# Optimization experiments

Hardware: AMD Instinct MI355X
Metric: run time of the kernel (lower is better)

The kernel has to match this reference:

```python
"""One post-norm (DeepNorm) hybrid decoder layer with a gated parallel token-mixing sublayer and a squared-ReLU MLP.

Mixing sublayer (Griffin-style gated parallel merge):
  h = x (post-norm residual stream, already normalised by the previous layer's LayerNorm)
  proj = h @ w_in  -> columns split into: [dilated-attention q/k/v for 3 head groups | differential-attention q1,q2,k1,k2,v | two D-wide gate pre-activations]
  branch A: LongNet dilated causal sliding-window attention, head groups with (window, dilation) = (128,1),(512,4),(2048,16); keys gathered by stride;
            the groups' outputs for each head slot are combined with weights proportional to their softmax denominators; projected to D by w_proj_a
  branch B: causal differential attention (softmax(q1k1) - lambda*softmax(q2k2)) V, per-head RMSNorm, *(1-lambda_init); projected to D by w_proj_b
  both branches add a shared T5 relative-position bias (32 log buckets, one table for all heads of both mixers)
  merged = sigmoid(g_A)*y_A + sigmoid(g_B)*y_B ; mix = merged @ w_out
  x1 = LayerNorm(alpha*x + mix)
Channel sublayer: y = LayerNorm(alpha*x1 + relu(x1 @ w_mlp1)^2 @ w_mlp2)

Inputs: x (BATCH, SEQ, D_MODEL) float32 plus per-layer parameters (leading DEPTH axis) and the shared bias table.
Output: (BATCH, SEQ, D_MODEL).
"""
import math
import jax, jax.numpy as jnp
from jax import lax
import numpy as np

D_MODEL = 1024
BATCH = 4
SEQ = 8192
DEPTH = 1

HEAD_DIM = 64
DIL_PAIRS = ((128, 1), (512, 4), (2048, 16))
N_GROUPS = len(DIL_PAIRS)
H_A = 8
H_B = 8
DV_B = 2 * HEAD_DIM
D_FF = 4 * D_MODEL
NUM_BUCKETS = 32
T5_MAX_DISTANCE = 128
BLK = 128
LN_EPS = 1e-5
NEG_INF = -1e30
H_TOTAL = N_GROUPS * H_A + H_B
W_A_OUT = H_A * HEAD_DIM
W_B_OUT = H_B * DV_B
COLS_A = 3 * N_GROUPS * H_A * HEAD_DIM
COLS_B_QK = 4 * H_B * HEAD_DIM
COLS_B = COLS_B_QK + H_B * DV_B
COLS_GATE = 2 * D_MODEL
COLS_IN = COLS_A + COLS_B + COLS_GATE
DEEPNORM_ALPHA = (2.0 * DEPTH) ** 0.25
DEEPNORM_BETA = (8.0 * DEPTH) ** -0.25


def t5_bucket(dist):
    """Causal T5 bucketing of non-negative query-key token distances."""
    n = jnp.maximum(dist, 0)
    max_exact = NUM_BUCKETS // 2
    nf = jnp.maximum(n, 1).astype(jnp.float32)
    large = max_exact + (jnp.log(nf / max_exact) / math.log(T5_MAX_DISTANCE / max_exact)
                         * (NUM_BUCKETS - max_exact)).astype(jnp.int32)
    large = jnp.minimum(large, NUM_BUCKETS - 1)
    return jnp.where(n < max_exact, n, large)


def layer_norm(x, g, b):
    xf = x.astype(jnp.float32)
    mu = jnp.mean(xf, axis=-1, keepdims=True)
    var = jnp.mean(jnp.square(xf - mu), axis=-1, keepdims=True)
    return ((xf - mu) * lax.rsqrt(var + LN_EPS) * g + b).astype(x.dtype)


def rms_norm(x, g):
    xf = x.astype(jnp.float32)
    return xf * lax.rsqrt(jnp.mean(jnp.square(xf), axis=-1, keepdims=True) + LN_EPS) * g


def dilated_group_attention(q, k, v, bias_table, dil, n_steps):
    """Causal dilated sliding window: query t attends t, t-d, ..., t-n_steps*d.
    q,k,v: (B,S,H,dh); bias_table: (NUM_BUCKETS,H).
    Returns normalised outputs (B,S,H,dh) and log softmax denominators (B,S,H)."""
    B, S, H, dh = q.shape
    L = S // dil
    nb = -(-L // BLK)
    Lp = nb * BLK

    def to_blocks(t):
        t = t.reshape(B, L, dil, H, dh).transpose(0, 2, 1, 3, 4)
        t = jnp.pad(t, ((0, 0), (0, 0), (0, Lp - L), (0, 0), (0, 0)))
        return t.reshape(B, dil, nb, BLK, H, dh)

    def with_prev(t):
        prev = jnp.pad(t, ((0, 0), (0, 0), (1, 0), (0, 0), (0, 0), (0, 0)))[:, :, :-1]
        return jnp.concatenate([prev, t], axis=3)

    qb = to_blocks(q * (HEAD_DIM ** -0.5))
    kw = with_prev(to_blocks(k))
    vw = with_prev(to_blocks(v))
    s = jnp.einsum('brnqhd,brnkhd->brnhqk', qb, kw).astype(jnp.float32)

    qi = jnp.arange(BLK)[:, None]
    ki = jnp.arange(2 * BLK)[None, :]
    steps = BLK + qi - ki
    bias = bias_table[t5_bucket(steps * dil)].astype(jnp.float32).transpose(2, 0, 1)
    in_band = (steps >= 0) & (steps <= n_steps)
    first_ok = (jnp.arange(nb)[:, None, None] > 0) | (ki >= BLK)[None]
    valid = in_band[None] & first_ok
    s = jnp.where(valid[None, None, :, None], s + bias, NEG_INF)

    m = jnp.max(s, axis=-1, keepdims=True)
    p = jnp.exp(s - m)
    den = jnp.sum(p, axis=-1, keepdims=True)
    o = jnp.einsum('brnhqk,brnkhd->brnqhd', p, vw) / jnp.moveaxis(den, 3, 4)
    lse = jnp.moveaxis((m + jnp.log(den))[..., 0], 3, 4)

    o = o.reshape(B, dil, Lp, H, dh)[:, :, :L].transpose(0, 2, 1, 3, 4).reshape(B, S, H, dh)
    lse = lse.reshape(B, dil, Lp, H)[:, :, :L].transpose(0, 2, 1, 3).reshape(B, S, H)
    return o, lse


def diff_attention(q1, q2, k1, k2, v, bias_table, lam):
    """Causal differential attention swept over 128-query blocks.
    q*,k*: (B,S,H,dh); v: (B,S,H,2dh); bias_table: (NUM_BUCKETS,H); lam: scalar."""
    B, S, H, dh = q1.shape
    nb = S // BLK
    kpos = jnp.arange(S)
    scale = HEAD_DIM ** -0.5

    def block(n):
        qpos = n * BLK + jnp.arange(BLK)
        dist = qpos[:, None] - kpos[None, :]
        bias = bias_table[t5_bucket(dist)].astype(jnp.float32).transpose(2, 0, 1)
        causal = dist >= 0

        def attn_map(qf, kf):
            qb = lax.dynamic_slice_in_dim(qf, n * BLK, BLK, axis=1)
            s = jnp.einsum('bqhd,bkhd->bhqk', qb, kf).astype(jnp.float32) * scale + bias
            return jax.nn.softmax(jnp.where(causal, s, NEG_INF), axis=-1)

        a = attn_map(q1, k1) - lam * attn_map(q2, k2)
        return jnp.einsum('bhqk,bkhe->bqhe', a, v)

    out = lax.map(block, jnp.arange(nb))
    return out.transpose(1, 0, 2, 3, 4).reshape(B, S, H, DV_B)


def mixing_sublayer(h, w_in, b_gate, lq1, lk1, lq2, lk2, subln_g, rel_bias,
                    w_proj_a, w_proj_b, w_out, layer_idx):
    B, S, D = h.shape
    proj = h @ w_in

    pa = proj[..., :COLS_A].reshape(B, S, 3, N_GROUPS, H_A, HEAD_DIM)
    outs, lses = [], []
    for g, (win, dil) in enumerate(DIL_PAIRS):
        o, l = dilated_group_attention(pa[:, :, 0, g], pa[:, :, 1, g], pa[:, :, 2, g],
                                       rel_bias[:, g * H_A:(g + 1) * H_A], dil, win // dil)
        outs.append(o)
        lses.append(l)
    wts = jax.nn.softmax(jnp.stack(lses), axis=0)
    o_a = jnp.sum(wts[..., None] * jnp.stack(outs), axis=0)
    y_a = o_a.reshape(B, S, W_A_OUT).astype(h.dtype) @ w_proj_a

    pb = proj[..., COLS_A:COLS_A + COLS_B]
    qk = pb[..., :COLS_B_QK].reshape(B, S, 4, H_B, HEAD_DIM)
    v_b = pb[..., COLS_B_QK:].reshape(B, S, H_B, DV_B)
    lam_init = 0.8 - 0.6 * math.exp(-0.3 * layer_idx)
    lam = (jnp.exp(jnp.sum(lq1.astype(jnp.float32) * lk1.astype(jnp.float32)))
           - jnp.exp(jnp.sum(lq2.astype(jnp.float32) * lk2.astype(jnp.float32))) + lam_init)
    o_b = diff_attention(qk[:, :, 0], qk[:, :, 1], qk[:, :, 2], qk[:, :, 3], v_b,
                         rel_bias[:, N_GROUPS * H_A:], lam)
    o_b = rms_norm(o_b, subln_g) * (1.0 - lam_init)
    y_b = o_b.reshape(B, S, W_B_OUT).astype(h.dtype) @ w_proj_b

    gates = jax.nn.sigmoid(proj[..., COLS_A + COLS_B:] + b_gate).reshape(B, S, 2, D)
    return (gates[:, :, 0] * y_a + gates[:, :, 1] * y_b) @ w_out


def setup_inputs(seed: int = 0) -> dict:
    key = jax.random.key(seed)
    ks = jax.random.split(key, 20)
    nrm = jax.random.normal
    beta = DEEPNORM_BETA
    col_scale = np.ones((COLS_IN,), dtype=np.float32)
    col_scale[2 * N_GROUPS * H_A * HEAD_DIM:COLS_A] = beta
    col_scale[COLS_A + COLS_B_QK:COLS_A + COLS_B] = beta
    return {
        "x": nrm(ks[0], (BATCH, SEQ, D_MODEL), jnp.float32),
        "w_in": nrm(ks[1], (DEPTH, D_MODEL, COLS_IN), jnp.float32) * (D_MODEL ** -0.5) * jnp.asarray(col_scale),
        "b_gate": 0.1 * nrm(ks[2], (DEPTH, COLS_GATE), jnp.float32),
        "lambda_q1": 0.1 * nrm(ks[3], (DEPTH, HEAD_DIM), jnp.float32),
        "lambda_k1": 0.1 * nrm(ks[4], (DEPTH, HEAD_DIM), jnp.float32),
        "lambda_q2": 0.1 * nrm(ks[5], (DEPTH, HEAD_DIM), jnp.float32),
        "lambda_k2": 0.1 * nrm(ks[6], (DEPTH, HEAD_DIM), jnp.float32),
        "subln_g": 1.0 + 0.05 * nrm(ks[7], (DEPTH, DV_B), jnp.float32),
        "rel_bias": 0.1 * nrm(ks[8], (NUM_BUCKETS, H_TOTAL), jnp.float32),
        "w_proj_a": nrm(ks[9], (DEPTH, W_A_OUT, D_MODEL), jnp.float32) * beta * (W_A_OUT ** -0.5),
        "w_proj_b": nrm(ks[10], (DEPTH, W_B_OUT, D_MODEL), jnp.float32) * beta * (W_B_OUT ** -0.5),
        "w_out": nrm(ks[11], (DEPTH, D_MODEL, D_MODEL), jnp.float32) * beta * (D_MODEL ** -0.5),
        "ln1_g": 1.0 + 0.05 * nrm(ks[12], (DEPTH, D_MODEL), jnp.float32),
        "ln1_b": 0.02 * nrm(ks[13], (DEPTH, D_MODEL), jnp.float32),
        "ln2_g": 1.0 + 0.05 * nrm(ks[14], (DEPTH, D_MODEL), jnp.float32),
        "ln2_b": 0.02 * nrm(ks[15], (DEPTH, D_MODEL), jnp.float32),
        "w_mlp1": nrm(ks[16], (DEPTH, D_MODEL, D_FF), jnp.float32) * beta * (D_MODEL ** -0.5),
        "w_mlp2": nrm(ks[17], (DEPTH, D_FF, D_MODEL), jnp.float32) * beta * (D_FF ** -0.5),
    }


def reference(x, w_in, b_gate, lambda_q1, lambda_k1, lambda_q2, lambda_k2, subln_g, rel_bias,
              w_proj_a, w_proj_b, w_out, ln1_g, ln1_b, ln2_g, ln2_b, w_mlp1, w_mlp2):
    h = x
    for l in range(DEPTH):
        mix = mixing_sublayer(h, w_in[l], b_gate[l], lambda_q1[l], lambda_k1[l], lambda_q2[l],
                              lambda_k2[l], subln_g[l], rel_bias, w_proj_a[l], w_proj_b[l],
                              w_out[l], l)
        h = layer_norm(DEEPNORM_ALPHA * h + mix, ln1_g[l], ln1_b[l])
        ff = jnp.square(jax.nn.relu(h @ w_mlp1[l])) @ w_mlp2[l]
        h = layer_norm(DEEPNORM_ALPHA * h + ff, ln2_g[l], ln2_b[l])
    return h
```

## Files before the change

kernel.hip:

```cpp
#include <hip/hip_runtime.h>
#include <hip/hip_cooperative_groups.h>
#include <cstdio>
#include <cstdint>
namespace cg = cooperative_groups;
namespace pg8 {
#define PG8_LAS __attribute__((address_space(3)))
typedef unsigned short bf16_t;
typedef short bf16x8 __attribute__((ext_vector_type(8)));
typedef float f32x4 __attribute__((ext_vector_type(4)));
typedef unsigned u32x4 __attribute__((ext_vector_type(4)));
constexpr int BM = 256, BK = 64, HALF = 128, HTB = HALF * BK * 2  , STAGE_BYTES = 8 * HTB, NXCD = 8, WGM = 8;

__host__ __device__ __forceinline__ int lds_byte(int r, int c) { const int st = (r >> 4) * 2 + (c >> 5), rr = r & 15, cc = c & 31, ob = rr * 64 + cc * 2; return st * 1024 + (ob ^ (((ob >> 9) & 1) << 5)); }
__host__ __device__ __forceinline__ void stage_rc(int b, int& R, int& C) { const int st = b / 1024, sb = b % 1024, swz = sb ^ (((sb >> 9) & 1) << 5); R = (st >> 1) * 16 + swz / 64; C = (st & 1) * 32 + (swz % 64) / 2; }
__host__ __device__ __forceinline__ int perm32(int rho) { const int n = rho >> 4, i = rho & 15; return 8 * (i >> 2) + 4 * n + (i & 3); }

struct Unit { int pm, pn; };
struct Gemm { const bf16_t* A; const bf16_t* Bt; int M, N, K; };

struct StaticOrder {
    int nM, nN, nwg, G, c;
    __host__ __device__ void init(int M, int N, int G_, int c_) { nM = M / BM; nN = N / BM; nwg = nM * nN; G = G_; c = c_; }
    __host__ __device__ bool next(int i, Unit& u) const {
        const long L = (long)i * G + c; if (L >= nwg) return false;
// ... 452 lines not shown
  { float sacc=pB0[0]+pB0[1]; _Pragma("unroll") for(int r=2;r<16;++r)sacc+=pB0[r]; _Pragma("unroll") for(int r=0;r<16;++r)sacc+=pB1[r]; l_reg+=sacc;
    pw0=(u32x4){PKW(pB0,0),PKW(pB0,2),PKW(pB0,4),PKW(pB0,6)};pw1=(u32x4){PKW(pB0,8),PKW(pB0,10),PKW(pB0,12),PKW(pB0,14)};pw2=(u32x4){PKW(pB1,0),PKW(pB1,2),PKW(pB1,4),PKW(pB1,6)};pw3=(u32x4){PKW(pB1,8),PKW(pB1,10),PKW(pB1,12),PKW(pB1,14)};
    SBAR(); pv(o,vb0+sl_cur,PAF(0),PAF(1),PAF(2),PAF(3)); }
  #undef PKW
  #undef PAF
  #undef VFR
  #undef PIN
  #undef MX3
  #undef GAPA
  #undef GAPB
  #undef EX
  #undef VRD
  #undef KRD
  #undef STEP
  #undef ENDW
  {auto rr=__builtin_amdgcn_permlane32_swap(__float_as_uint(l_reg),__float_as_uint(l_reg),false,false);l_reg=__uint_as_float(rr[0])+__uint_as_float(rr[1]);}
  if(hi==0)wsf[32+r32]=l_reg;asm volatile("s_waitcnt lgkmcnt(0)":::"memory");
  float rli[16];
  #pragma unroll
  for(int r=0;r<16;++r)rli[r]=__builtin_amdgcn_rcpf(wsf[32+crow(r,hi)]);
  bf16*Ow=O+(long)(q0+wid*QBLK)*DM;
  { bf16*stg=(bf16*)(shm+LDS_OST)+wid*2048;
    #pragma unroll
    for(int r=0;r<16;++r){const int orow=crow(r,hi);
      #pragma unroll
      for(int d0=0;d0<2;++d0)stg[orow*64+d0*32+r32]=__float2bfloat16(o[d0][r]*rli[r]);}
    asm volatile("s_waitcnt lgkmcnt(0)":::"memory");
    #pragma unroll
    for(int i=0;i<4;++i){const int row=i*8+(lane>>3),ch=lane&7; const u32x4 v=*(const u32x4*)(stg+row*64+ch*8); ATTN_STORE16(Ow+(long)row*DM+ch*8,v);} }
  asm volatile("s_waitcnt lgkmcnt(0)\n\ts_barrier":::"memory");
  __builtin_amdgcn_sched_barrier(0);
  #undef DMA_K
  #undef DMA_V
  #undef CMASK
  #undef START
  #undef RESC
  #undef ROT
}
constexpr int ATTN_LDS_BYTES=LDS_BYTES;
#undef SBAR
#undef WAIT_BAR
}
constexpr int SEQ = 8192, DMODEL = 1024, M = 4 * SEQ, FF = 4096, COLS_A = 4608, COLS_B2 = 5120;
constexpr float LN_EPS = 1e-5f, LOG2E = 1.4426950408889634f;
constexpr float DN_ALPHA = 1.189207115002721f;
constexpr size_t MiB = 1u << 20;
constexpr size_t WS_WIN = 0, WS_WPA = 19 * MiB, WS_WPB = 20 * MiB, WS_WO = 22 * MiB, WS_W1 = 24 * MiB, WS_W2 = 32 * MiB;
constexpr size_t WS_R1 = 40 * MiB;
constexpr size_t WS_R2 = 328 * MiB;
constexpr size_t WS_OG = WS_R2, WS_LSE = WS_R2 + 96 * MiB;
constexpr size_t WS_XB = 427 * MiB;
constexpr size_t WS_OA = WS_R1, WS_QB = WS_R1 + 32 * MiB, WS_O1 = WS_R1 + 224 * MiB, WS_O2 = WS_R2;
constexpr size_t WS_OB = WS_R1 + 32 * MiB, WS_GATES = WS_R1 + 96 * MiB, WS_TMP = WS_R1 + 224 * MiB, WS_MERGED = WS_XB;
constexpr size_t WS_Z = WS_R1, WS_X1B = WS_XB, WS_H = WS_R1 + 128 * MiB, WS_END = 491 * MiB;
constexpr int RING_BYTES = 131072, LDS_BYTES = 147456;

#define GAS __attribute__((address_space(1)))
#define LAS __attribute__((address_space(3)))
typedef unsigned short bf16;
typedef unsigned v4u __attribute__((ext_vector_type(4)));
typedef unsigned v2u __attribute__((ext_vector_type(2)));
typedef float f32x4 __attribute__((ext_vector_type(4)));
typedef float f32x16 __attribute__((ext_vector_type(16)));
typedef short bf16x8 __attribute__((ext_vector_type(8)));
typedef short s16x4 __attribute__((ext_vector_type(4)));
#define LDS_WAIT() asm volatile("s_waitcnt lgkmcnt(0)" ::: "memory")
__device__ __forceinline__ unsigned f2bf(float f) { unsigned u = __builtin_bit_cast(unsigned, f); return (u + 0x7fffu + ((u >> 16) & 1u)) >> 16; }
__device__ __forceinline__ unsigned pk2(float lo, float hi) { return f2bf(lo) | (f2bf(hi) << 16); }
__device__ __forceinline__ float blo(unsigned w) { return __uint_as_float(w << 16); }
__device__ __forceinline__ float bhi(unsigned w) { return __uint_as_float(w & 0xffff0000u); }
__device__ __forceinline__ float wave_sum(float v) {
#pragma unroll
    for (int o = 1; o < 64; o <<= 1) v += __shfl_xor(v, o);
    return v;
}
__device__ __forceinline__ int t5_bucket(int n) {
    if (n < 16) return n;
    const float v = logf((float)n / 16.0f) / 2.0794415416798357f * 16.0f;
    int l = 16 + (int)v; return l > 31 ? 31 : l;
}
__device__ __forceinline__ void p0_transpose_item(const float* W, int K, int N, bf16* WT, LAS float* scr, int item, int lane) {
    const int nblk = N / 32, kb = item / nblk, nb = item % nblk, k0 = 64 * kb, n0 = 32 * nb;
#pragma unroll 8
    for (int i = 0; i < 32; ++i) { const int kk = 2 * i + (lane >> 5); scr[kk * 33 + (lane & 31)] = W[(size_t)(k0 + kk) * N + n0 + (lane & 31)]; }
    LDS_WAIT(); asm volatile("" ::: "memory");
    const int c = lane & 7;
#pragma unroll
    for (int j = 0; j < 4; ++j) { const int n = (lane >> 3) + 8 * j; const LAS float* s = scr + (8 * c) * 33 + n;
        v4u o; o.x = pk2(s[0 * 33], s[1 * 33]); o.y = pk2(s[2 * 33], s[3 * 33]); o.z = pk2(s[4 * 33], s[5 * 33]); o.w = pk2(s[6 * 33], s[7 * 33]);
        *(v4u*)(WT + (size_t)(n0 + n) * K + k0 + 8 * c) = o; }
    LDS_WAIT(); asm volatile("" ::: "memory");
}

namespace attn_a {
constexpr int KP = 144, LDS_KS = 0, LDS_VS = 384 * KP, LDS_TAB = 2 * 384 * KP;
typedef __attribute__((address_space(3))) const char* lds_cptr;
typedef short v4i16_t __attribute__((ext_vector_type(4)));
__device__ __forceinline__ s16x4 vtr(lds_cptr p) { return __builtin_bit_cast(s16x4, __builtin_amdgcn_ds_read_tr16_b64_v4i16((__attribute__((address_space(3))) v4i16_t*)p)); }
typedef float f32x2_t __attribute__((ext_vector_type(2))); typedef __bf16 bf16x2_t __attribute__((ext_vector_type(2)));
__device__ __forceinline__ unsigned cvtpk(float lo, float hi) { f32x2_t v = {lo, hi}; bf16x2_t b = __builtin_convertvector(v, bf16x2_t); return __builtin_bit_cast(unsigned, b); }
__device__ __forceinline__ void unit(int g, int h, int blk, const bf16* qa, const bf16* ka, const bf16* va, bf16* og, float* lse, const float* rel_bias, LAS unsigned char* lds) {
    const int tid = threadIdx.x, lane = tid & 63, r32 = lane & 31, hi = lane >> 5; const int wid = __builtin_amdgcn_readfirstlane(tid >> 6);
    const int sh = 2 * g, Lm1 = (SEQ >> sh) - 1, p0 = blk * 256;
    const bool first = ((p0 & Lm1) == 0);
    const size_t gofs = (size_t)g * ((size_t)M * 512);
    const bf16* kg = ka + gofs + h * 64; const bf16* vg = va + gofs + h * 64;
#pragma unroll
    for (int it = 0; it < 6; ++it) { const int idx = it * 512 + tid, row = idx >> 3, ch = idx & 7; const long prow = (long)p0 - 128 + row;
        v4u kv4 = {0u, 0u, 0u, 0u}, vv4 = {0u, 0u, 0u, 0u};
        if (!(first && row < 128)) { kv4 = *(const v4u*)(kg + prow * 512 + ch * 8); vv4 = *(const v4u*)(vg + prow * 512 + ch * 8); }
        *(LAS v4u*)(lds + LDS_KS + row * KP + ch * 16) = kv4; *(LAS v4u*)(lds + LDS_VS + row * KP + ch * 16) = vv4; }
    LAS float* tab = (LAS float*)(lds + LDS_TAB);
    if (tid < 129) tab[tid] = rel_bias[t5_bucket(tid << sh) * 32 + g * 8 + h] * LOG2E;
    bf16x8 qr[4];
    { const bf16* qrow = qa + gofs + (size_t)(p0 + wid * 32 + r32) * 512 + h * 64 + hi * 8;
#pragma unroll
      for (int d0 = 0; d0 < 4; ++d0) qr[d0] = *(const bf16x8*)(qrow + d0 * 16); }
    __syncthreads();
    f32x16 S[5];
    { const LAS unsigned char* kb = lds + LDS_KS + (wid * 32 + r32) * KP + hi * 16;
#pragma unroll
      for (int c = 0; c < 5; ++c) { f32x16 a = {};
#pragma unroll
          for (int d0 = 0; d0 < 4; ++d0) { const bf16x8 kf = *(const LAS bf16x8*)(kb + c * 32 * KP + d0 * 32); a = __builtin_amdgcn_mfma_f32_32x32x16_bf16(kf, qr[d0], a, 0, 0, 0); }
          S[c] = a; } }
    float mx = -1e30f;
#pragma unroll
    for (int c = 0; c < 5; ++c)
#pragma unroll
        for (int i = 0; i < 16; ++i) { const int cr = (i & 3) + 8 * (i >> 2) + 4 * hi; const int steps = r32 + 128 - 32 * c - cr;
            bool valid = (steps >= 0) && (steps <= 128); if (first) valid = valid && (wid * 32 + 32 * c + cr >= 128);
            const int si = steps < 0 ? 0 : (steps > 128 ? 128 : steps);
            const float v = valid ? S[c][i] + tab[si] : -1e30f; S[c][i] = v; mx = fmaxf(mx, v); }
    mx = fmaxf(mx, __shfl_xor(mx, 32));
    float l = 0.f;
#pragma unroll
    for (int c = 0; c < 5; ++c)
#pragma unroll
        for (int i = 0; i < 16; ++i) { const float p = __builtin_amdgcn_exp2f(S[c][i] - mx); S[c][i] = p; l += p; }
    l += __shfl_xor(l, 32);
    f32x16 O[2]; O[0] = f32x16{}; O[1] = f32x16{};
    { const lds_cptr vb = (lds_cptr)(lds + LDS_VS) + (wid * 32 + 4 * hi + ((lane & 15) >> 2)) * KP + ((lane >> 4) & 1) * 32 + (lane & 3) * 8;
#pragma unroll
      for (int c = 0; c < 5; ++c)
#pragma unroll
          for (int s = 0; s < 2; ++s) { v4u pw; pw.x = cvtpk(S[c][8 * s], S[c][8 * s + 1]); pw.y = cvtpk(S[c][8 * s + 2], S[c][8 * s + 3]); pw.z = cvtpk(S[c][8 * s + 4], S[c][8 * s + 5]); pw.w = cvtpk(S[c][8 * s + 6], S[c][8 * s + 7]);
              const bf16x8 pk = __builtin_bit_cast(bf16x8, pw);
#pragma unroll
              for (int db = 0; db < 2; ++db) { const s16x4 lo = vtr(vb + (c * 32 + 16 * s) * KP + db * 64), h4 = vtr(vb + (c * 32 + 16 * s + 8) * KP + db * 64);
                  const bf16x8 vf = (bf16x8){lo[0], lo[1], lo[2], lo[3], h4[0], h4[1], h4[2], h4[3]};
                  O[db] = __builtin_amdgcn_mfma_f32_32x32x16_bf16(vf, pk, O[db], 0, 0, 0); } } }
    const float rl = 1.0f / l;
    const int p = p0 + wid * 32 + r32, bb = p >> 13, pp = p & 8191, rr = pp >> (13 - sh), ii = pp & Lm1; const int tok = (bb << 13) + (ii << sh) + rr;
    bf16* orow = og + gofs + (size_t)tok * 512 + h * 64 + 4 * hi;
#pragma unroll
    for (int db = 0; db < 2; ++db)
#pragma unroll
        for (int k4 = 0; k4 < 4; ++k4) { v2u w; w.x = cvtpk(O[db][4 * k4] * rl, O[db][4 * k4 + 1] * rl); w.y = cvtpk(O[db][4 * k4 + 2] * rl, O[db][4 * k4 + 3] * rl);
            *(v2u*)(orow + 32 * db + 8 * k4) = w; }
    if (hi == 0) lse[(size_t)g * ((size_t)M * 8) + (size_t)tok * 8 + h] = mx + __builtin_amdgcn_logf(l);
    __syncthreads();
}
}
namespace attn_b2 {
constexpr int KBUF = 8192, VBUF = 16384, NKS = 4, NVS = 5, L_K = 0, L_V = NKS * KBUF, L_END = NKS * KBUF + NVS * VBUF;
typedef __attribute__((address_space(3))) const char* lds_cptr;
using attn_a::vtr; using attn_a::cvtpk;
__device__ __forceinline__ void glds16(const void* gsrc, unsigned lds_dst) { unsigned keep;
    asm volatile("s_mov_b32 %0, m0\n\ts_mov_b32 m0, %2\n\ts_nop 0\n\tglobal_load_lds_dwordx4 %1, off\n\ts_mov_b32 m0, %0" : "=&s"(keep) : "v"(gsrc), "s"(lds_dst) : "memory"); }
template <int THR> __device__ __forceinline__ void unit(int qb, const bf16* Q, const bf16* K, const bf16* V, bf16* O, attn_body::lds_fptr tab, LAS unsigned char* lds) {
    const int tid = threadIdx.x, lane = tid & 63, r32 = lane & 31, hi = lane >> 5; const int wid = __builtin_amdgcn_readfirstlane(tid >> 6);
    const int q0 = qb * 256, NT = 4 * qb + 4, qrel = wid * 32 + r32;
    const unsigned lds0 = (unsigned)(uintptr_t)lds;
    const int krow = 8 * wid + (lane >> 3), kc = (lane & 7) ^ ((krow >> 1) & 7);
    const bf16* ksrc = K + krow * 64 + kc * 8;
    const int vrow0 = 8 * wid + (lane >> 4), vrow1 = vrow0 + 4, vc0 = (lane & 15) ^ ((vrow0 & 3) << 2), vc1 = (lane & 15) ^ ((vrow1 & 3) << 2);
    const bf16* vsrc0 = V + vrow0 * 128 + vc0 * 8; const bf16* vsrc1 = V + vrow1 * 128 + vc1 * 8;
    const unsigned kdst = lds0 + L_K + wid * 1024, vdst = lds0 + L_V + wid * 2048;
#define B2_DMA(tile, ks, vs) do { const int tt_ = (tile) < NT ? (tile) : NT - 1; \
        glds16(ksrc + (size_t)tt_ * 4096, (unsigned)__builtin_amdgcn_readfirstlane(kdst + (ks) * KBUF)); \
        glds16(vsrc0 + (size_t)tt_ * 8192, (unsigned)__builtin_amdgcn_readfirstlane(vdst + (vs) * VBUF)); \
        glds16(vsrc1 + (size_t)tt_ * 8192, (unsigned)__builtin_amdgcn_readfirstlane(vdst + (vs) * VBUF + 1024)); } while (0)
#define B2_WAITBAR(n) asm volatile("s_waitcnt vmcnt(" #n ") lgkmcnt(0)\n\ts_barrier" ::: "memory")
    B2_DMA(0, 0, 0); B2_DMA(1, 1, 1); B2_DMA(2, 2, 2);
    bf16x8 qr[4];
    { const bf16* qrow = Q + (size_t)(q0 + qrel) * 64 + hi * 8;
#pragma unroll
      for (int d0 = 0; d0 < 4; ++d0) qr[d0] = *(const bf16x8*)(qrow + d0 * 16); }
    asm volatile("s_waitcnt vmcnt(0)" ::: "memory");
    B2_WAITBAR(0);
    float m = 0.f, l = 0.f;
    f32x16 negm = f32x16{};
    f32x16 Oa[4]; Oa[0] = f32x16{}; Oa[1] = f32x16{}; Oa[2] = f32x16{}; Oa[3] = f32x16{};
    bf16x8 pk[4];
    const int sw = (r32 >> 1) & 7;
    int aK[4];
#pragma unroll
    for (int d0 = 0; d0 < 4; ++d0) aK[d0] = L_K + r32 * 128 + (((2 * d0 + hi) ^ sw) << 4);
    const int q4 = (lane & 15) >> 2, blk = (lane >> 4) & 1, p = lane & 3;
    int aV[4];
#pragma unroll
    for (int db = 0; db < 4; ++db) aV[db] = L_V + (4 * hi + q4) * 256 + ((((db ^ q4) << 2) + blk * 2 + (p >> 1)) << 4) + (p & 1) * 8;
// ... 11 lines not shown
        { const int k3 = (ks + 3) & 3; int v3 = vs + 3; v3 = v3 >= NVS ? v3 - NVS : v3; B2_DMA((t) + 3, k3, v3); } \
        f32x16 p0 = negm, p1 = negm; \
_Pragma("unroll") \
        for (int d0 = 0; d0 < 4; ++d0) { const bf16x8 kf0 = *(const LAS bf16x8*)(lds + aK[d0] + ks * KBUF), kf1 = *(const LAS bf16x8*)(lds + aK[d0] + ks * KBUF + 4096); \
            p0 = __builtin_amdgcn_mfma_f32_32x32x16_bf16(kf0, qr[d0], p0, 0, 0, 0); p1 = __builtin_amdgcn_mfma_f32_32x32x16_bf16(kf1, qr[d0], p1, 0, 0, 0); } \
        if ((t) >= NT - 6) attn_body::bmask(p0, p1, (t) - (NT - 4), qrel, hi, tab); \
        float ra = MX3(p0[0], p0[1], p1[0]), rb = MX3(p0[2], p0[3], p1[1]); ra = MX3(ra, p1[2], p1[3]); \
_Pragma("unroll") \
        for (int i = 4; i < 16; i += 4) { ra = MX3(ra, p0[i], p0[i + 1]); rb = MX3(rb, p0[i + 2], p0[i + 3]); ra = MX3(ra, p1[i], p1[i + 1]); rb = MX3(rb, p1[i + 2], p1[i + 3]); } \
        float rm = fmaxf(ra, rb); rm = fmaxf(rm, __shfl_xor(rm, 32)); \
        const bool resc = !(HASPREV) || __any(rm > (float)THR); \
        float al = 1.f; \
        if (resc) { const float dl = (HASPREV) ? fmaxf(rm, 0.f) : rm; m += dl; if (HASPREV) { al = __builtin_amdgcn_exp2f(-dl); l *= al; } \
_Pragma("unroll") \
            for (int i = 0; i < 16; ++i) { p0[i] -= dl; p1[i] -= dl; negm[i] = -m; } } \
        float sum = 0.f; \
_Pragma("unroll") \
        for (int i = 0; i < 16; ++i) { p0[i] = __builtin_amdgcn_exp2f(p0[i]); p1[i] = __builtin_amdgcn_exp2f(p1[i]); sum += p0[i] + p1[i]; } \
        l += sum; \
        if (HASPREV) { const int vp_ = vs == 0 ? NVS - 1 : vs - 1; B2_PV(vp_); } \
        if (resc) { \
_Pragma("unroll") \
            for (int db = 0; db < 4; ++db) \
_Pragma("unroll") \
                for (int i = 0; i < 16; ++i) Oa[db][i] *= al; } \
_Pragma("unroll") \
        for (int s = 0; s < 2; ++s) { v4u w0, w1; \
            w0.x = cvtpk(p0[8 * s], p0[8 * s + 1]); w0.y = cvtpk(p0[8 * s + 2], p0[8 * s + 3]); w0.z = cvtpk(p0[8 * s + 4], p0[8 * s + 5]); w0.w = cvtpk(p0[8 * s + 6], p0[8 * s + 7]); \
            w1.x = cvtpk(p1[8 * s], p1[8 * s + 1]); w1.y = cvtpk(p1[8 * s + 2], p1[8 * s + 3]); w1.z = cvtpk(p1[8 * s + 4], p1[8 * s + 5]); w1.w = cvtpk(p1[8 * s + 6], p1[8 * s + 7]); \
            pk[s] = __builtin_bit_cast(bf16x8, w0); pk[2 + s] = __builtin_bit_cast(bf16x8, w1); } \
        ks = (ks + 1) & 3; vs = vs + 1 == NVS ? 0 : vs + 1; \
        B2_WAITBAR(6); \
    } while (0)
    B2_STEP(0, false);
    for (int t = 1; t < NT; ++t) B2_STEP(t, true);
    { const int vp_ = vs == 0 ? NVS - 1 : vs - 1; B2_PV(vp_); }
#undef B2_STEP
#undef MX3
#undef B2_PV
#undef B2_DMA
    l += __shfl_xor(l, 32);
    const float rl = 1.0f / l;
    bf16* orow = O + (size_t)(q0 + qrel) * 1024 + 4 * hi;
#pragma unroll
    for (int db = 0; db < 4; ++db)
#pragma unroll
        for (int k4 = 0; k4 < 4; ++k4) { v2u w; w.x = cvtpk(Oa[db][4 * k4] * rl, Oa[db][4 * k4 + 1] * rl); w.y = cvtpk(Oa[db][4 * k4 + 2] * rl, Oa[db][4 * k4 + 3] * rl);
            *(v2u*)(orow + 32 * db + 8 * k4) = w; }
    B2_WAITBAR(0);
#undef B2_WAITBAR
}
}

constexpr int NPHASE = 12;
#ifndef MK_N_LAUNCHES
#define MK_N_LAUNCHES 1
#endif
struct Args { const float* in[18]; float* out; unsigned char* ws; int ph_lo, ph_hi; };
__device__ __forceinline__ void ln_rows(const float* zin, float* fout, bf16* bout, const float* gam, const float* bet, int gw, int ngw, int lane) {
    f32x4 gv[4], bv[4];
#pragma unroll
    for (int j = 0; j < 4; ++j) { gv[j] = *(const f32x4*)(gam + 4 * (64 * j + lane)); bv[j] = *(const f32x4*)(bet + 4 * (64 * j + lane)); }
    for (int m = gw; m < M; m += ngw) {
        const f32x4* xr = (const f32x4*)(zin + (size_t)m * 1024) + lane;
        f32x4 v[4]; float s = 0.f;
#pragma unroll
        for (int j = 0; j < 4; ++j) { v[j] = xr[64 * j]; s += (v[j].x + v[j].y) + (v[j].z + v[j].w); }
        const float mean = wave_sum(s) * (1.f / 1024.f); float s2 = 0.f;
#pragma unroll
        for (int j = 0; j < 4; ++j) { v[j] = v[j] - mean; s2 += (v[j].x * v[j].x + v[j].y * v[j].y) + (v[j].z * v[j].z + v[j].w * v[j].w); }
        const float rstd = 1.f / sqrtf(wave_sum(s2) * (1.f / 1024.f) + LN_EPS);
        f32x4* fo = (f32x4*)(fout + (size_t)m * 1024) + lane;
#pragma unroll
        for (int j = 0; j < 4; ++j) { v[j] = v[j] * rstd * gv[j] + bv[j]; fo[64 * j] = v[j]; }
        if (bout) { v2u* bo = (v2u*)(bout + (size_t)m * 1024) + lane;
#pragma unroll
            for (int j = 0; j < 4; ++j) { v2u w; w.x = pk2(v[j].x, v[j].y); w.y = pk2(v[j].z, v[j].w); bo[64 * j] = w; } }
    }
}

__global__ void __launch_bounds__(512, 2) fwd_mega(Args args) {
    extern __shared__ __attribute__((aligned(16))) unsigned char lds[];
    cg::grid_group grid = cg::this_grid();
    LAS unsigned char* L = (LAS unsigned char*)lds;
#define TIDS const int tid = threadIdx.x, lane = tid & 63, wave = __builtin_amdgcn_readfirstlane(tid >> 6); (void)tid; (void)lane; (void)wave
#define GRIDV const int G = gridDim.x, bx = blockIdx.x, vcu = (bx & 7) * (G >> 3) + (bx >> 3); (void)vcu
#define WSP(name, off) bf16* name = (bf16*)(args.ws + (off))
#define IN(k) (args.ph_lo <= (k) && (k) < args.ph_hi)
#define SEAM(k) do { if (IN(k) && IN((k) + 1)) { asm volatile("s_waitcnt vmcnt(0) lgkmcnt(0)" ::: "memory"); grid.sync(); __builtin_amdgcn_fence(__ATOMIC_ACQUIRE, "agent"); asm volatile("s_waitcnt vmcnt(0)" ::: "memory"); } } while (0)

    if (IN(0)) {
        TIDS; GRIDV; const int gw = vcu * 8 + wave, ngw = G * 8; const float* x = args.in[0];
        WSP(WinT, WS_WIN); WSP(WpaT, WS_WPA); WSP(WpbT, WS_WPB); WSP(WoT, WS_WO); WSP(W1T, WS_W1); WSP(W2T, WS_W2); WSP(XB, WS_XB);
        LAS float* scr = (LAS float*)(L + wave * 16384);
        constexpr int I_IN = 16 * 304, I_PA = 8 * 32, I_PB = 16 * 32, I_O = 16 * 32, I_1 = 16 * 128, I_2 = 64 * 32;
        constexpr int NITEMS = I_IN + I_PA + I_PB + I_O + I_1 + I_2;
        for (int it = gw; it < NITEMS; it += ngw) {
            int r = it;
            if (r < I_IN) { p0_transpose_item(args.in[1], 1024, 9728, WinT, scr, r, lane); continue; } r -= I_IN;
            if (r < I_PA) { p0_transpose_item(args.in[9], 512, 1024, WpaT, scr, r, lane); continue; } r -= I_PA;
            if (r < I_PB) { p0_transpose_item(args.in[10], 1024, 1024, WpbT, scr, r, lane); continue; } r -= I_PB;
            if (r < I_O) { p0_transpose_item(args.in[11], 1024, 1024, WoT, scr, r, lane); continue; } r -= I_O;
            if (r < I_1) { p0_transpose_item(args.in[16], 1024, 4096, W1T, scr, r, lane); continue; } r -= I_1;
            p0_transpose_item(args.in[17], 4096, 1024, W2T, scr, r, lane);
        }
        for (int m = gw; m < M; m += ngw) {
            const f32x4* xr = (const f32x4*)(x + (size_t)m * 1024) + lane; v2u* bo = (v2u*)(XB + (size_t)m * 1024) + lane;
#pragma unroll
            for (int j = 0; j < 4; ++j) { const f32x4 v = xr[64 * j]; v2u w; w.x = pk2(v.x, v.y); w.y = pk2(v.z, v.w); bo[64 * j] = w; }
        }
    }
    SEAM(0);
    if (IN(1)) {
        GRIDV; WSP(XB, WS_XB); WSP(WinT, WS_WIN); WSP(QA, WS_R1);
        pg8::Gemm g{XB, WinT, M, COLS_A, 1024}; pg8::StaticOrder S; S.init(M, COLS_A, G, bx);
        pg8::EpiA E{QA};
        pg8::gemm_phase<pg8::EpiA, pg8::StaticOrder, true, true>(L, g, S, E);
    }
    SEAM(1);
    if (IN(2)) {
        GRIDV; WSP(QA, WS_R1); WSP(OG, WS_OG); float* LSE = (float*)(args.ws + WS_LSE);
        const bf16* KA = QA + (size_t)3 * M * 512; const bf16* VA = KA + (size_t)3 * M * 512;
        for (int u = vcu; u < 3072; u += G) attn_a::unit(u >> 10, (u >> 7) & 7, u & 127, QA, KA, VA, OG, LSE, args.in[8], L);
    }
    SEAM(2);
    if (IN(3)) {
        { TIDS; GRIDV; const int gw = vcu * 8 + wave, ngw = G * 8; WSP(OG, WS_OG); const float* LSE = (const float*)(args.ws + WS_LSE); WSP(OA, WS_OA);
          for (int m = gw; m < M; m += ngw) {
            { const int hh = lane >> 3; float l0 = LSE[(size_t)m * 8 + hh], l1 = LSE[(size_t)M * 8 + (size_t)m * 8 + hh], l2 = LSE[(size_t)2 * M * 8 + (size_t)m * 8 + hh];
              const float mx = fmaxf(l0, fmaxf(l1, l2)); float w0 = exp2f(l0 - mx), w1 = exp2f(l1 - mx), w2 = exp2f(l2 - mx); const float rs = 1.f / (w0 + w1 + w2); w0 *= rs; w1 *= rs; w2 *= rs;
              const v4u a = *(const v4u*)(OG + (size_t)m * 512 + lane * 8), b = *(const v4u*)(OG + (size_t)M * 512 + (size_t)m * 512 + lane * 8), c = *(const v4u*)(OG + (size_t)2 * M * 512 + (size_t)m * 512 + lane * 8);
              v4u o;
              o.x = pk2(w0 * blo(a.x) + w1 * blo(b.x) + w2 * blo(c.x), w0 * bhi(a.x) + w1 * bhi(b.x) + w2 * bhi(c.x));
              o.y = pk2(w0 * blo(a.y) + w1 * blo(b.y) + w2 * blo(c.y), w0 * bhi(a.y) + w1 * bhi(b.y) + w2 * bhi(c.y));
              o.z = pk2(w0 * blo(a.z) + w1 * blo(b.z) + w2 * blo(c.z), w0 * bhi(a.z) + w1 * bhi(b.z) + w2 * bhi(c.z));
              o.w = pk2(w0 * blo(a.w) + w1 * blo(b.w) + w2 * blo(c.w), w0 * bhi(a.w) + w1 * bhi(b.w) + w2 * bhi(c.w));
              *(v4u*)(OA + (size_t)m * 512 + lane * 8) = o; }
          } }
        GRIDV; WSP(XB, WS_XB); WSP(WinT, WS_WIN); WSP(QB, WS_QB);
        pg8::Gemm g{XB, WinT + (size_t)COLS_A * 1024, M, 3072, 1024}; pg8::StaticOrder S; S.init(M, 3072, G, bx);
        pg8::EpiB E{QB};
        pg8::gemm_phase<pg8::EpiB, pg8::StaticOrder, true, true>(L, g, S, E);
// ... 49 lines not shown
        pg8::gemm_phase<pg8::EpiSig, pg8::StaticOrder, true, true>(L, g, S, E);
    }
    SEAM(5);
    if (IN(6)) {
        GRIDV; WSP(OA, WS_OA); WSP(OB, WS_OB); WSP(WpaT, WS_WPA); WSP(WpbT, WS_WPB); WSP(TMP, WS_TMP); WSP(MERGED, WS_MERGED); WSP(GATES, WS_GATES);
        { pg8::Gemm g{OA, WpaT, M, 1024, 512}; pg8::StaticOrder S; S.init(M, 1024, G, bx);
          pg8::EpiGate<false> E{GATES, nullptr, TMP};
          pg8::gemm_phase<pg8::EpiGate<false>, pg8::StaticOrder, true, true>(L, g, S, E); }
        { pg8::Gemm g{OB, WpbT, M, 1024, 1024}; pg8::StaticOrder S; S.init(M, 1024, G, bx);
          pg8::EpiGate<true> E{GATES + 1024, TMP, MERGED};
          pg8::gemm_phase<pg8::EpiGate<true>, pg8::StaticOrder, true, true>(L, g, S, E); }
    }
    SEAM(6);
    if (IN(7)) {
        GRIDV; WSP(MERGED, WS_MERGED); WSP(WoT, WS_WO); const float* x = args.in[0]; float* Z = (float*)(args.ws + WS_Z);
        pg8::Gemm g{MERGED, WoT, M, 1024, 1024}; pg8::StaticOrder S; S.init(M, 1024, G, bx);
        pg8::EpiZ E{x, Z, DN_ALPHA};
        pg8::gemm_phase<pg8::EpiZ, pg8::StaticOrder, true, true>(L, g, S, E);
    }
    SEAM(7);
    if (IN(8)) { TIDS; GRIDV; WSP(X1B, WS_X1B); float* Z = (float*)(args.ws + WS_Z); ln_rows(Z, Z, X1B, args.in[12], args.in[13], vcu * 8 + wave, G * 8, lane); }
    SEAM(8);
    if (IN(9)) {
        GRIDV; WSP(X1B, WS_X1B); WSP(W1T, WS_W1); WSP(HB, WS_H);
        pg8::Gemm g{X1B, W1T, M, FF, 1024}; pg8::StaticOrder S; S.init(M, FF, G, bx);
        pg8::EpiRelu2 E{HB};
        pg8::gemm_phase<pg8::EpiRelu2, pg8::StaticOrder, true, true>(L, g, S, E);
    }
    SEAM(9);
    if (IN(10)) {
        GRIDV; WSP(HB, WS_H); WSP(W2T, WS_W2);
        pg8::Gemm g{HB, W2T, M, 1024, FF}; pg8::StaticOrder S; S.init(M, 1024, G, bx);
        float* Z = (float*)(args.ws + WS_Z); pg8::EpiZ E{Z, Z, DN_ALPHA};
        pg8::gemm_phase<pg8::EpiZ, pg8::StaticOrder, true, true>(L, g, S, E);
    }
    SEAM(10);
    if (IN(11)) { TIDS; GRIDV; const float* Z = (const float*)(args.ws + WS_Z); ln_rows(Z, args.out, nullptr, args.in[14], args.in[15], vcu * 8 + wave, G * 8, lane); }
#undef IN
#undef SEAM
}

extern "C" void kernel_launch(void* const* d_in, const int* in_sizes, int n_in, void* d_out, int out_size, void* d_ws, size_t ws_size, hipStream_t stream) {
    static int grid = 0;
    if (grid == 0) {
        if (n_in != 18 || in_sizes[0] != M * DMODEL || out_size != M * DMODEL || ws_size < WS_END) { fprintf(stderr, "kernel_launch: unexpected shapes (n_in %d, x %d, out %d, ws %zu)\n", n_in, n_in > 0 ? in_sizes[0] : -1, out_size, ws_size); grid = -1; return; }
        int dev = 0, cus = 0, per_cu = 0;
        hipGetDevice(&dev); hipDeviceGetAttribute(&cus, hipDeviceAttributeMultiprocessorCount, dev);
        if (hipFuncSetAttribute((const void*)fwd_mega, hipFuncAttributeMaxDynamicSharedMemorySize, LDS_BYTES) != hipSuccess) { fprintf(stderr, "kernel_launch: hipFuncSetAttribute failed\n"); grid = -1; return; }
        if (hipOccupancyMaxActiveBlocksPerMultiprocessor(&per_cu, (const void*)fwd_mega, 512, LDS_BYTES) != hipSuccess || per_cu < 1) { fprintf(stderr, "kernel_launch: occupancy query says %d\n", per_cu); per_cu = 1; }
        (void)hipGetLastError();
        grid = cus * 1;
    }
    if (grid < 0) return;
    Args a{};
    for (int i = 0; i < 18; ++i) a.in[i] = (const float*)d_in[i];
    a.out = (float*)d_out; a.ws = (unsigned char*)d_ws;
    constexpr int NL = MK_N_LAUNCHES;
    for (int li = 0; li < NL; ++li) {
        a.ph_lo = (NL == 1) ? 0 : li; a.ph_hi = (NL == 1) ? NPHASE : li + 1;
        void* kargs[] = {&a};
        const hipError_t e = hipLaunchCooperativeKernel((const void*)fwd_mega, dim3(grid), dim3(512), kargs, LDS_BYTES, stream);
        if (e != hipSuccess) { fprintf(stderr, "kernel_launch: cooperative launch %d failed: %s (grid %d)\n", li, hipGetErrorString(e), grid); break; }
    }
}
```

Measured before the change: 3.073 ms.

## Replace grid syncs with hierarchical XCD barrier, pad V LDS rows, batch LayerNorm rows

Swaps the cooperative grid.sync at most phase seams for a custom two-level barrier. Blocks first gather per XCD, then one leader per XCD meets at a global counter held in zero-initialised workspace words. This is meant to cut cross-die atomic traffic at each seam, at the price of a memset per launch, spin-timeout fallbacks and a subtle correctness risk. It also gives the dilated-attention V tile its own LDS row pitch to change bank behaviour for the transposed reads. The LayerNorm row loop now processes two rows per iteration to raise memory-level parallelism.

```diff
diff --git a/kernel.hip b/kernel.hip
--- a/kernel.hip
+++ b/kernel.hip
@@ -528,7 +528,7 @@
 constexpr size_t WS_XB = 427 * MiB;
 constexpr size_t WS_OA = WS_R1, WS_QB = WS_R1 + 32 * MiB, WS_O1 = WS_R1 + 224 * MiB, WS_O2 = WS_R2;
 constexpr size_t WS_OB = WS_R1 + 32 * MiB, WS_GATES = WS_R1 + 96 * MiB, WS_TMP = WS_R1 + 224 * MiB, WS_MERGED = WS_XB;
-constexpr size_t WS_Z = WS_R1, WS_X1B = WS_XB, WS_H = WS_R1 + 128 * MiB, WS_END = 491 * MiB;
+constexpr size_t WS_Z = WS_R1, WS_X1B = WS_XB, WS_H = WS_R1 + 128 * MiB, WS_CTL = 496 * MiB, CTL_BYTES = 16384, WS_END = 497 * MiB;
 constexpr int RING_BYTES = 131072, LDS_BYTES = 147456;
 
 #define GAS __attribute__((address_space(1)))
@@ -569,7 +569,7 @@
 }
 
 namespace attn_a {
-constexpr int KP = 144, LDS_KS = 0, LDS_VS = 384 * KP, LDS_TAB = 2 * 384 * KP;
+constexpr int KP = 144, VP = 192, LDS_KS = 0, LDS_VS = 384 * KP, LDS_TAB = 384 * KP + 384 * VP;
 typedef __attribute__((address_space(3))) const char* lds_cptr;
 typedef short v4i16_t __attribute__((ext_vector_type(4)));
 __device__ __forceinline__ s16x4 vtr(lds_cptr p) { return __builtin_bit_cast(s16x4, __builtin_amdgcn_ds_read_tr16_b64_v4i16((__attribute__((address_space(3))) v4i16_t*)p)); }
@@ -585,7 +585,7 @@
     for (int it = 0; it < 6; ++it) { const int idx = it * 512 + tid, row = idx >> 3, ch = idx & 7; const long prow = (long)p0 - 128 + row;
         v4u kv4 = {0u, 0u, 0u, 0u}, vv4 = {0u, 0u, 0u, 0u};
         if (!(first && row < 128)) { kv4 = *(const v4u*)(kg + prow * 512 + ch * 8); vv4 = *(const v4u*)(vg + prow * 512 + ch * 8); }
-        *(LAS v4u*)(lds + LDS_KS + row * KP + ch * 16) = kv4; *(LAS v4u*)(lds + LDS_VS + row * KP + ch * 16) = vv4; }
+        *(LAS v4u*)(lds + LDS_KS + row * KP + ch * 16) = kv4; *(LAS v4u*)(lds + LDS_VS + row * VP + ch * 16) = vv4; }
     LAS float* tab = (LAS float*)(lds + LDS_TAB);
     if (tid < 129) tab[tid] = rel_bias[t5_bucket(tid << sh) * 32 + g * 8 + h] * LOG2E;
     bf16x8 qr[4];
@@ -616,14 +616,14 @@
         for (int i = 0; i < 16; ++i) { const float p = __builtin_amdgcn_exp2f(S[c][i] - mx); S[c][i] = p; l += p; }
     l += __shfl_xor(l, 32);
     f32x16 O[2]; O[0] = f32x16{}; O[1] = f32x16{};
-    { const lds_cptr vb = (lds_cptr)(lds + LDS_VS) + (wid * 32 + 4 * hi + ((lane & 15) >> 2)) * KP + ((lane >> 4) & 1) * 32 + (lane & 3) * 8;
+    { const lds_cptr vb = (lds_cptr)(lds + LDS_VS) + (wid * 32 + 4 * hi + ((lane & 15) >> 2)) * VP + ((lane >> 4) & 1) * 32 + (lane & 3) * 8;
 #pragma unroll
       for (int c = 0; c < 5; ++c)
 #pragma unroll
           for (int s = 0; s < 2; ++s) { v4u pw; pw.x = cvtpk(S[c][8 * s], S[c][8 * s + 1]); pw.y = cvtpk(S[c][8 * s + 2], S[c][8 * s + 3]); pw.z = cvtpk(S[c][8 * s + 4], S[c][8 * s + 5]); pw.w = cvtpk(S[c][8 * s + 6], S[c][8 * s + 7]);
               const bf16x8 pk = __builtin_bit_cast(bf16x8, pw);
 #pragma unroll
-              for (int db = 0; db < 2; ++db) { const s16x4 lo = vtr(vb + (c * 32 + 16 * s) * KP + db * 64), h4 = vtr(vb + (c * 32 + 16 * s + 8) * KP + db * 64);
+              for (int db = 0; db < 2; ++db) { const s16x4 lo = vtr(vb + (c * 32 + 16 * s) * VP + db * 64), h4 = vtr(vb + (c * 32 + 16 * s + 8) * VP + db * 64);
                   const bf16x8 vf = (bf16x8){lo[0], lo[1], lo[2], lo[3], h4[0], h4[1], h4[2], h4[3]};
                   O[db] = __builtin_amdgcn_mfma_f32_32x32x16_bf16(vf, pk, O[db], 0, 0, 0); } } }
     const float rl = 1.0f / l;
@@ -741,6 +741,74 @@
 }
 }
 
+#define XB_TMO      128
+#define XB_XCNT(j)  (256  + 64 * (j))
+#define XB_XSUB(j)  (1280 + 64 * (j))
+#define XB_XGEN(j)  (2304 + 64 * (j))
+#define XB_TOP      3328
+#define XB_TOPGEN   3392
+#define XCD_BAR_WORDS 3456
+#define XB_SPIN_CAP (1u << 18)
+
+__device__ __forceinline__ unsigned xb_ld(unsigned* p)              { return __hip_atomic_load(p, __ATOMIC_RELAXED, __HIP_MEMORY_SCOPE_AGENT); }
+__device__ __forceinline__ unsigned xb_add(unsigned* p, unsigned v) { return __hip_atomic_fetch_add(p, v, __ATOMIC_RELAXED, __HIP_MEMORY_SCOPE_AGENT); }
+__device__ __forceinline__ unsigned xb_xcc_id() { return (unsigned)__builtin_amdgcn_s_getreg((3 << 11) | 20) & 0xFu; }
+#define XB_SPIN(cond, bar) do { unsigned _sp = 0; while (cond) { __builtin_amdgcn_s_sleep(1); \
+    if ((++_sp & 255u) == 0u) { if (xb_ld(&(bar)[XB_TMO])) break; if (_sp > XB_SPIN_CAP) { atomicAdd(&(bar)[XB_TMO], 1u); break; } } } } while (0)
+
+struct XcdBarrier {
+    unsigned* bar; unsigned x;
+    volatile LAS unsigned* st;
+};
+
+__device__ __forceinline__ XcdBarrier xcd_barrier_post(unsigned* bar, volatile LAS unsigned* st) {
+    XcdBarrier b; b.bar = bar; b.x = xb_xcc_id(); b.st = st;
+    if (threadIdx.x == 0) (void)xb_add(&bar[XB_XCNT(b.x)], 1u);
+    return b;
+}
+__device__ __forceinline__ void xcd_barrier_complete(unsigned* bar, unsigned x, unsigned& nloc, unsigned& nx) {
+    const unsigned G = gridDim.x * gridDim.y * gridDim.z;
+    unsigned sum, cnt, mine, sp = 0u;
+    for (;;) {
+        sum = 0u; cnt = 0u; mine = 0u;
+#pragma unroll
+        for (unsigned j = 0; j < 16; ++j) { const unsigned c = xb_ld(&bar[XB_XCNT(j)]); sum += c; cnt += (c > 0u) ? 1u : 0u; mine = (j == x) ? c : mine; }
+        if (sum == G) break;
+        __builtin_amdgcn_s_sleep(1);
+        if ((++sp & 255u) == 0u) { if (xb_ld(&bar[XB_TMO])) break; if (sp > XB_SPIN_CAP) { atomicAdd(&bar[XB_TMO], 1u); break; } }
+    }
+    nloc = mine > 0u ? mine : 1u; nx = cnt > 0u ? cnt : 1u;
+}
+
+__device__ __forceinline__ void xcd_barrier(const XcdBarrier& b) {
+    asm volatile("s_waitcnt vmcnt(0)" ::: "memory");
+    __syncthreads();
+    if (threadIdx.x == 0) {
+        unsigned* bar = b.bar;
+        __builtin_amdgcn_s_waitcnt(0);
+        unsigned nloc = b.st[0], nx = b.st[1];
+        if (nloc == 0u) { xcd_barrier_complete(bar, b.x, nloc, nx); b.st[0] = nloc; b.st[1] = nx; }
+        const unsigned old = xb_add(&bar[XB_XSUB(b.x)], 1u);
+        const unsigned gen = old / nloc;
+        if (old + 1u == (gen + 1u) * nloc) {
+            __builtin_amdgcn_fence(__ATOMIC_RELEASE, "agent");
+            asm volatile("s_waitcnt vmcnt(0)" ::: "memory");
+            const unsigned og = xb_add(&bar[XB_TOP], 1u);
+            const unsigned tg = og / nx;
+            if (og + 1u == (tg + 1u) * nx) xb_add(&bar[XB_TOPGEN], 1u);
+            else XB_SPIN(xb_ld(&bar[XB_TOPGEN]) == tg, bar);
+            __builtin_amdgcn_fence(__ATOMIC_ACQUIRE, "agent");
+            xb_add(&bar[XB_XGEN(b.x)], 1u);
+            asm volatile("s_waitcnt vmcnt(0)" ::: "memory");
+        } else {
+            XB_SPIN(xb_ld(&bar[XB_XGEN(b.x)]) == gen, bar);
+            __builtin_amdgcn_fence(__ATOMIC_ACQUIRE, "agent");
+            asm volatile("s_waitcnt vmcnt(0)" ::: "memory");
+        }
+    }
+    __syncthreads();
+}
+
 constexpr int NPHASE = 12;
 #ifndef MK_N_LAUNCHES
 #define MK_N_LAUNCHES 1
@@ -750,21 +818,29 @@
     f32x4 gv[4], bv[4];
 #pragma unroll
     for (int j = 0; j < 4; ++j) { gv[j] = *(const f32x4*)(gam + 4 * (64 * j + lane)); bv[j] = *(const f32x4*)(bet + 4 * (64 * j + lane)); }
-    for (int m = gw; m < M; m += ngw) {
-        const f32x4* xr = (const f32x4*)(zin + (size_t)m * 1024) + lane;
-        f32x4 v[4]; float s = 0.f;
-#pragma unroll
-        for (int j = 0; j < 4; ++j) { v[j] = xr[64 * j]; s += (v[j].x + v[j].y) + (v[j].z + v[j].w); }
-        const float mean = wave_sum(s) * (1.f / 1024.f); float s2 = 0.f;
-#pragma unroll
-        for (int j = 0; j < 4; ++j) { v[j] = v[j] - mean; s2 += (v[j].x * v[j].x + v[j].y * v[j].y) + (v[j].z * v[j].z + v[j].w * v[j].w); }
-        const float rstd = 1.f / sqrtf(wave_sum(s2) * (1.f / 1024.f) + LN_EPS);
-        f32x4* fo = (f32x4*)(fout + (size_t)m * 1024) + lane;
-#pragma unroll
-        for (int j = 0; j < 4; ++j) { v[j] = v[j] * rstd * gv[j] + bv[j]; fo[64 * j] = v[j]; }
-        if (bout) { v2u* bo = (v2u*)(bout + (size_t)m * 1024) + lane;
-#pragma unroll
-            for (int j = 0; j < 4; ++j) { v2u w; w.x = pk2(v[j].x, v[j].y); w.y = pk2(v[j].z, v[j].w); bo[64 * j] = w; } }
+    for (int m0 = gw; m0 < M; m0 += 2 * ngw) {
+        f32x4 v[2][4]; float s1[2] = {0.f, 0.f};
+#pragma unroll
+        for (int r = 0; r < 2; ++r) { const f32x4* xr = (const f32x4*)(zin + (size_t)(m0 + r * ngw) * 1024) + lane;
+#pragma unroll
+            for (int j = 0; j < 4; ++j) v[r][j] = xr[64 * j]; }
+#pragma unroll
+        for (int r = 0; r < 2; ++r)
+#pragma unroll
+            for (int j = 0; j < 4; ++j) s1[r] += (v[r][j].x + v[r][j].y) + (v[r][j].z + v[r][j].w);
+        float rstd[2];
+#pragma unroll
+        for (int r = 0; r < 2; ++r) { const float mean = wave_sum(s1[r]) * (1.f / 1024.f); float s2 = 0.f;
+#pragma unroll
+            for (int j = 0; j < 4; ++j) { v[r][j] = v[r][j] - mean; s2 += (v[r][j].x * v[r][j].x + v[r][j].y * v[r][j].y) + (v[r][j].z * v[r][j].z + v[r][j].w * v[r][j].w); }
+            rstd[r] = 1.f / sqrtf(wave_sum(s2) * (1.f / 1024.f) + LN_EPS); }
+#pragma unroll
+        for (int r = 0; r < 2; ++r) { const size_t m = (size_t)(m0 + r * ngw); f32x4* fo = (f32x4*)(fout + m * 1024) + lane;
+#pragma unroll
+            for (int j = 0; j < 4; ++j) { v[r][j] = v[r][j] * rstd[r] * gv[j] + bv[j]; fo[64 * j] = v[r][j]; }
+            if (bout) { v2u* bo = (v2u*)(bout + m * 1024) + lane;
+#pragma unroll
+                for (int j = 0; j < 4; ++j) { v2u w; w.x = pk2(v[r][j].x, v[r][j].y); w.y = pk2(v[r][j].z, v[r][j].w); bo[64 * j] = w; } } }
     }
 }
 
@@ -772,11 +848,15 @@
     extern __shared__ __attribute__((aligned(16))) unsigned char lds[];
     cg::grid_group grid = cg::this_grid();
     LAS unsigned char* L = (LAS unsigned char*)lds;
+    volatile LAS unsigned* bst = (volatile LAS unsigned*)(L + LDS_BYTES - 16);
+    if (threadIdx.x < 2) bst[threadIdx.x] = 0u;
+    __syncthreads();
+    const XcdBarrier xbar = xcd_barrier_post((unsigned*)(args.ws + WS_CTL), bst);
 #define TIDS const int tid = threadIdx.x, lane = tid & 63, wave = __builtin_amdgcn_readfirstlane(tid >> 6); (void)tid; (void)lane; (void)wave
 #define GRIDV const int G = gridDim.x, bx = blockIdx.x, vcu = (bx & 7) * (G >> 3) + (bx >> 3); (void)vcu
 #define WSP(name, off) bf16* name = (bf16*)(args.ws + (off))
 #define IN(k) (args.ph_lo <= (k) && (k) < args.ph_hi)
-#define SEAM(k) do { if (IN(k) && IN((k) + 1)) { asm volatile("s_waitcnt vmcnt(0) lgkmcnt(0)" ::: "memory"); grid.sync(); __builtin_amdgcn_fence(__ATOMIC_ACQUIRE, "agent"); asm volatile("s_waitcnt vmcnt(0)" ::: "memory"); } } while (0)
+#define SEAM(k) do { if (IN(k) && IN((k) + 1)) { if ((k) == 0) { asm volatile("s_waitcnt vmcnt(0) lgkmcnt(0)" ::: "memory"); grid.sync(); __builtin_amdgcn_fence(__ATOMIC_ACQUIRE, "agent"); asm volatile("s_waitcnt vmcnt(0)" ::: "memory"); } else xcd_barrier(xbar); } } while (0)
 
     if (IN(0)) {
         TIDS; GRIDV; const int gw = vcu * 8 + wave, ngw = G * 8; const float* x = args.in[0];
@@ -932,6 +1012,7 @@
         grid = cus * 1;
     }
     if (grid < 0) return;
+    if (hipMemsetAsync((char*)d_ws + WS_CTL, 0, CTL_BYTES, stream) != hipSuccess) { fprintf(stderr, "kernel_launch: memset of the barrier words failed\n"); return; }
     Args a{};
     for (int i = 0; i < 18; ++i) a.in[i] = (const float*)d_in[i];
     a.out = (float*)d_out; a.ws = (unsigned char*)d_ws;
```

Result: faster. 2.699 ms (-12.2%).
